# Kernel tuning notes

Hardware: AMD Instinct MI355X
Metric: run time of the kernel (lower is better)

Reference implementation:

```python
"""Hybrid streaming-encoder residual block (Hymba-style parallel head groups).

Per layer i (DEPTH layers, residual stream x of shape (BATCH, SEQ, D_MODEL)):
  x = x + 1/2 * SwiGLU_1(RMSNorm(x))                         # macaron half-step FFN
  h = RMSNorm(x); [b, c, u, q, k, v] = h @ W_in                # one combined input projection
  y_conv = b * causal_depthwise_conv3(c * u)                   # short gated conv group
  y_sb   = StickBreakingAttention(QKNorm(q), QKNorm(k), v)     # stick-breaking group
  x = x + concat([y_conv, y_sb]) @ W_out                       # one output projection
  x = x + 1/2 * SwiGLU_2(RMSNorm(x))                         # macaron half-step FFN
  x = x + sigmoid(RMSNorm(x) @ W_g) * (p[i] @ W_p)             # per-layer input embedding
Inputs: x (BATCH, SEQ, D_MODEL) f32, p (DEPTH, BATCH, SEQ, PLE_DIM) f32, stacked per-layer weights.
Output: (BATCH, SEQ, D_MODEL).
"""
import jax, jax.numpy as jnp
from jax import lax
import numpy as np

D_MODEL = 1024
BATCH = 4
SEQ = 8192
DEPTH = 1

Q_BLOCK = 128
PLE_DIM = 256
CONV_DIM = D_MODEL // 2
CONV_WIDTH = 3
SB_HEADS = 8
SB_HEAD_DIM = 64
SB_DIM = SB_HEADS * SB_HEAD_DIM
MIX_WIDTH = CONV_DIM + SB_DIM
IN_PROJ_DIM = 3 * CONV_DIM + 3 * SB_DIM
D_FF = 2816
FFN_RES = 0.5
EPS = 1e-6


def _rmsnorm(x, g):
    xf = x.astype(jnp.float32)
    y = xf * lax.rsqrt(jnp.mean(xf * xf, axis=-1, keepdims=True) + EPS)
    return (y * g.astype(jnp.float32)).astype(x.dtype)


def _swiglu(h, w_gate, w_up, w_down):
    return (jax.nn.silu(h @ w_gate) * (h @ w_up)) @ w_down


def _short_gated_conv(b, c, u, conv_w, conv_b):
    z = c * u
    rhs = conv_w[:, None, :].astype(z.dtype)
    y = lax.conv_general_dilated(
        z, rhs, window_strides=(1,), padding=[(CONV_WIDTH - 1, 0)],
        dimension_numbers=("NWC", "WIO", "NWC"), feature_group_count=CONV_DIM)
    return b * (y + conv_b.astype(z.dtype))


def _stick_breaking(q, k, v):
    S = q.shape[2]
    scale = SB_HEAD_DIM ** -0.5
    outs = []
    for t0 in range(0, S, Q_BLOCK):
        kl = t0 + Q_BLOCK
        qs = q[:, :, t0:t0 + Q_BLOCK]
        ks = k[:, :, :kl]
        vs = v[:, :, :kl]
        z = jnp.einsum("bhqd,bhkd->bhqk", qs, ks) * scale
        t_idx = t0 + jnp.arange(Q_BLOCK)[:, None]
        s_idx = jnp.arange(kl)[None, :]
        causal = s_idx < t_idx
        log_keep = jnp.where(causal, jax.nn.log_sigmoid(-z), 0.0)
        later = lax.cumsum(log_keep, axis=3, reverse=True) - log_keep
        a = jnp.where(causal, jnp.exp(jax.nn.log_sigmoid(z) + later), 0.0)
        outs.append(jnp.einsum("bhqk,bhkd->bhqd", a, vs))
    return jnp.concatenate(outs, axis=2)


def setup_inputs(seed: int = 0) -> dict:
    key = jax.random.key(seed)
    ks = jax.random.split(key, 24)
    f32 = jnp.float32

    def w(k, shape, fan_in):
        return jax.random.normal(k, shape, f32) * (fan_in ** -0.5)

    def gain(k, shape):
        return 1.0 + 0.05 * jax.random.normal(k, shape, f32)

    return {
        "x": jax.random.normal(ks[0], (BATCH, SEQ, D_MODEL), f32),
        "p": jax.random.normal(ks[1], (DEPTH, BATCH, SEQ, PLE_DIM), f32),
        "ffn1_norm": gain(ks[2], (DEPTH, D_MODEL)),
        "ffn1_w_gate": w(ks[3], (DEPTH, D_MODEL, D_FF), D_MODEL),
        "ffn1_w_up": w(ks[4], (DEPTH, D_MODEL, D_FF), D_MODEL),
        "ffn1_w_down": w(ks[5], (DEPTH, D_FF, D_MODEL), D_FF),
        "mix_norm": gain(ks[6], (DEPTH, D_MODEL)),
        "w_in": w(ks[7], (DEPTH, D_MODEL, IN_PROJ_DIM), D_MODEL),
        "conv_w": w(ks[8], (DEPTH, CONV_WIDTH, CONV_DIM), CONV_WIDTH),
        "conv_b": 0.02 * jax.random.normal(ks[9], (DEPTH, CONV_DIM), f32),
        "q_norm": gain(ks[10], (DEPTH, SB_HEAD_DIM)),
        "k_norm": gain(ks[11], (DEPTH, SB_HEAD_DIM)),
        "w_out": w(ks[12], (DEPTH, MIX_WIDTH, D_MODEL), MIX_WIDTH),
        "ffn2_norm": gain(ks[13], (DEPTH, D_MODEL)),
        "ffn2_w_gate": w(ks[14], (DEPTH, D_MODEL, D_FF), D_MODEL),
        "ffn2_w_up": w(ks[15], (DEPTH, D_MODEL, D_FF), D_MODEL),
        "ffn2_w_down": w(ks[16], (DEPTH, D_FF, D_MODEL), D_FF),
        "ple_norm": gain(ks[17], (DEPTH, D_MODEL)),
        "ple_w_gate": w(ks[18], (DEPTH, D_MODEL, D_MODEL), D_MODEL),
        "ple_w_proj": w(ks[19], (DEPTH, PLE_DIM, D_MODEL), PLE_DIM),
    }


def reference(x, p, ffn1_norm, ffn1_w_gate, ffn1_w_up, ffn1_w_down, mix_norm, w_in,
              conv_w, conv_b, q_norm, k_norm, w_out, ffn2_norm, ffn2_w_gate, ffn2_w_up,
              ffn2_w_down, ple_norm, ple_w_gate, ple_w_proj):
    B, S, _ = x.shape
    for i in range(DEPTH):
        x = x + FFN_RES * _swiglu(_rmsnorm(x, ffn1_norm[i]), ffn1_w_gate[i], ffn1_w_up[i], ffn1_w_down[i])

        h = _rmsnorm(x, mix_norm[i])
        proj = h @ w_in[i]
        b_g, c_g, u, q, k, v = jnp.split(
            proj, np.cumsum([CONV_DIM, CONV_DIM, CONV_DIM, SB_DIM, SB_DIM]).tolist(), axis=-1)

        y_conv = _short_gated_conv(b_g, c_g, u, conv_w[i], conv_b[i])

        def heads(t):
            return t.reshape(B, S, SB_HEADS, SB_HEAD_DIM).transpose(0, 2, 1, 3).astype(jnp.float32)
        qh = _rmsnorm(heads(q), q_norm[i])
        kh = _rmsnorm(heads(k), k_norm[i])
        y_sb = _stick_breaking(qh, kh, heads(v))
        y_sb = y_sb.transpose(0, 2, 1, 3).reshape(B, S, SB_DIM).astype(x.dtype)

        x = x + jnp.concatenate([y_conv, y_sb], axis=-1) @ w_out[i]

        x = x + FFN_RES * _swiglu(_rmsnorm(x, ffn2_norm[i]), ffn2_w_gate[i], ffn2_w_up[i], ffn2_w_down[i])

        gate = jax.nn.sigmoid(_rmsnorm(x, ple_norm[i]) @ ple_w_gate[i])
        x = x + gate * (p[i].astype(x.dtype) @ ple_w_proj[i])
    return x
```

## Files before the change

kernel.hip:

```cpp
#include <hip/hip_runtime.h>
#include <hip/hip_cooperative_groups.h>
#include <cstdio>
#include <cstdint>
namespace cg = cooperative_groups;
namespace pg8 {
#define PG8_LAS __attribute__((address_space(3)))
typedef unsigned short bf16_t;
typedef short bf16x8 __attribute__((ext_vector_type(8)));
typedef float f32x4 __attribute__((ext_vector_type(4)));
typedef unsigned u32x4 __attribute__((ext_vector_type(4)));
constexpr int BM = 256, BK = 64, HALF = 128, HTB = HALF * BK * 2  , STAGE_BYTES = 8 * HTB, NXCD = 8, WGM = 8;

__host__ __device__ __forceinline__ int lds_byte(int r, int c) { const int st = (r >> 4) * 2 + (c >> 5), rr = r & 15, cc = c & 31, ob = rr * 64 + cc * 2; return st * 1024 + (ob ^ (((ob >> 9) & 1) << 5)); }
__host__ __device__ __forceinline__ void stage_rc(int b, int& R, int& C) { const int st = b / 1024, sb = b % 1024, swz = sb ^ (((sb >> 9) & 1) << 5); R = (st >> 1) * 16 + swz / 64; C = (st & 1) * 32 + (swz % 64) / 2; }
__host__ __device__ __forceinline__ int perm32(int rho) { const int n = rho >> 4, i = rho & 15; return 8 * (i >> 2) + 4 * n + (i & 3); }

struct Unit { int pm, pn; };
struct Gemm { const bf16_t* A; const bf16_t* Bt; int M, N, K; };

struct StaticOrder {
    int nM, nN, nwg, G, c;
    __host__ __device__ void init(int M, int N, int G_, int c_) { nM = M / BM; nN = N / BM; nwg = nM * nN; G = G_; c = c_; }
    __host__ __device__ bool next(int i, Unit& u) const {
        const long L = (long)i * G + c; if (L >= nwg) return false;
        int wgid = (int)L; { const int q = nwg / NXCD, r = nwg % NXCD, xcd = wgid % NXCD, off = wgid / NXCD; wgid = (xcd < r ? xcd * (q + 1) : r * (q + 1) + (xcd - r) * q) + off; }
        const int nig = WGM * nN, gid = wgid / nig, fm = gid * WGM, gsz = (nM - fm) < WGM ? (nM - fm) : WGM;
        u.pm = fm + ((wgid % nig) % gsz); u.pn = (wgid % nig) / gsz; return true;
    }
    __device__ __forceinline__ void a_ready(const Unit&) const {}
    __device__ __forceinline__ void done(const Unit&) const {}
};

__device__ __forceinline__ unsigned cvt_pk_bf16(float lo, float hi) { unsigned r; asm volatile("v_cvt_pk_bf16_f32 %0, %1, %2" : "=v"(r) : "v"(lo), "v"(hi)); return r; }
typedef float f32x2 __attribute__((ext_vector_type(2)));
__device__ __forceinline__ float rs_of(float ss) { return rsqrtf(ss * (1.0f / 1024.0f) + 1e-6f); }
struct EpiSwiGLU {
    static constexpr bool PERM = true, AFTER_DRAIN = false;
    bf16_t* H; int ldh; const float* ss;
    __device__ __forceinline__ void operator()(const f32x4 (&acc)[2][2][4][2], const Unit& u, int wr, int wc, int fr, int fq) const {
        const int row0 = u.pm * BM + wr * 64 + fr, col0 = u.pn * HALF + wc * 32 + 8 * fq;
#pragma unroll
        for (int ai = 0; ai < 2; ++ai)
#pragma unroll
            for (int m = 0; m < 4; ++m) {
                const int row = row0 + ai * HALF + m * 16; const float rs = rs_of(ss[row]);
                unsigned ww[4];
#pragma unroll
                for (int n = 0; n < 2; ++n) { const f32x4 g = acc[ai][0][m][n] * rs, up = acc[ai][1][m][n] * rs; f32x4 hh;
#pragma unroll
                    for (int e = 0; e < 4; ++e) hh[e] = g[e] * __builtin_amdgcn_rcpf(1.0f + __builtin_amdgcn_exp2f(-1.4426950408889634f * g[e])) * up[e];
                    ww[2 * n] = cvt_pk_bf16(hh[0], hh[1]); ww[2 * n + 1] = cvt_pk_bf16(hh[2], hh[3]); }
                *(u32x4*)(H + (size_t)row * ldh + col0) = (u32x4){ww[0], ww[1], ww[2], ww[3]};
            }
    }
};
template <bool XF32> struct EpiResid {
    static constexpr bool PERM = true, AFTER_DRAIN = false;
    const float* xold; bf16_t* xb; float* ssq; float alpha;
    __device__ __forceinline__ void operator()(const f32x4 (&acc)[2][2][4][2], const Unit& u, int wr, int wc, int fr, int fq) const {
        const int row0 = u.pm * BM + wr * 64 + fr, colb = u.pn * BM + wc * 32 + 8 * fq;
#pragma unroll
        for (int ai = 0; ai < 2; ++ai)
#pragma unroll
            for (int m = 0; m < 4; ++m) {
                const int row = row0 + ai * HALF + m * 16; float s = 0.f;
#pragma unroll
                for (int bj = 0; bj < 2; ++bj) { const size_t off = (size_t)row * 1024 + colb + bj * HALF;
                    f32x4 o0, o1;
                    if (XF32) { o0 = *(const f32x4*)(xold + off); o1 = *(const f32x4*)(xold + off + 4); }
                    else { const u32x4 pw = *(const u32x4*)(xb + off);
                        o0[0] = __uint_as_float(pw[0] << 16); o0[1] = __uint_as_float(pw[0] & 0xffff0000u); o0[2] = __uint_as_float(pw[1] << 16); o0[3] = __uint_as_float(pw[1] & 0xffff0000u);
                        o1[0] = __uint_as_float(pw[2] << 16); o1[1] = __uint_as_float(pw[2] & 0xffff0000u); o1[2] = __uint_as_float(pw[3] << 16); o1[3] = __uint_as_float(pw[3] & 0xffff0000u); }
                    const f32x4 v0 = o0 + acc[ai][bj][m][0] * alpha, v1 = o1 + acc[ai][bj][m][1] * alpha;
                    *(u32x4*)(xb + off) = (u32x4){cvt_pk_bf16(v0[0], v0[1]), cvt_pk_bf16(v0[2], v0[3]), cvt_pk_bf16(v1[0], v1[1]), cvt_pk_bf16(v1[2], v1[3])};
                    s += (v0[0] * v0[0] + v0[1] * v0[1]) + (v0[2] * v0[2] + v0[3] * v0[3]) + (v1[0] * v1[0] + v1[1] * v1[1]) + (v1[2] * v1[2] + v1[3] * v1[3]); }
                s += __shfl_xor(s, 16); s += __shfl_xor(s, 32);
                if (fq == 0) __hip_atomic_fetch_add(ssq + row, s, __ATOMIC_RELAXED, __HIP_MEMORY_SCOPE_AGENT);
            }
    }
};
struct EpiScaleBf16 {
    static constexpr bool PERM = true, AFTER_DRAIN = false;
    bf16_t* O; int ldc; const float* ss;
    __device__ __forceinline__ void operator()(const f32x4 (&acc)[2][2][4][2], const Unit& u, int wr, int wc, int fr, int fq) const {
        const int row0 = u.pm * BM + wr * 64 + fr, colb = u.pn * BM + wc * 32 + 8 * fq;
#pragma unroll
        for (int ai = 0; ai < 2; ++ai)
#pragma unroll
            for (int m = 0; m < 4; ++m) {
                const int row = row0 + ai * HALF + m * 16; const float rs = ss ? rs_of(ss[row]) : 1.0f;
#pragma unroll
                for (int bj = 0; bj < 2; ++bj) { const f32x4 v0 = acc[ai][bj][m][0] * rs, v1 = acc[ai][bj][m][1] * rs;
                    *(u32x4*)(O + (size_t)row * ldc + colb + bj * HALF) = (u32x4){cvt_pk_bf16(v0[0], v0[1]), cvt_pk_bf16(v0[2], v0[3]), cvt_pk_bf16(v1[0], v1[1]), cvt_pk_bf16(v1[2], v1[3])}; }
            }
    }
};
struct EpiPle {
    static constexpr bool PERM = true, AFTER_DRAIN = false;
    const bf16_t* xold; float* out; const bf16_t* PP; const float* ss;
    __device__ __forceinline__ void operator()(const f32x4 (&acc)[2][2][4][2], const Unit& u, int wr, int wc, int fr, int fq) const {
        const int row0 = u.pm * BM + wr * 64 + fr, colb = u.pn * BM + wc * 32 + 8 * fq;
#pragma unroll
        for (int ai = 0; ai < 2; ++ai)
#pragma unroll
            for (int m = 0; m < 4; ++m) {
                const int row = row0 + ai * HALF + m * 16; const float rs = rs_of(ss[row]) * -1.4426950408889634f;
#pragma unroll
                for (int bj = 0; bj < 2; ++bj) { const size_t off = (size_t)row * 1024 + colb + bj * HALF;
                    const u32x4 xw = *(const u32x4*)(xold + off); const u32x4 pw = *(const u32x4*)(PP + off); f32x4 o0, o1;
                    o0[0] = __uint_as_float(xw[0] << 16); o0[1] = __uint_as_float(xw[0] & 0xffff0000u); o0[2] = __uint_as_float(xw[1] << 16); o0[3] = __uint_as_float(xw[1] & 0xffff0000u);
                    o1[0] = __uint_as_float(xw[2] << 16); o1[1] = __uint_as_float(xw[2] & 0xffff0000u); o1[2] = __uint_as_float(xw[3] << 16); o1[3] = __uint_as_float(xw[3] & 0xffff0000u);
                    f32x4 p0, p1; p0[0] = __uint_as_float(pw[0] << 16); p0[1] = __uint_as_float(pw[0] & 0xffff0000u); p0[2] = __uint_as_float(pw[1] << 16); p0[3] = __uint_as_float(pw[1] & 0xffff0000u);
                    p1[0] = __uint_as_float(pw[2] << 16); p1[1] = __uint_as_float(pw[2] & 0xffff0000u); p1[2] = __uint_as_float(pw[3] << 16); p1[3] = __uint_as_float(pw[3] & 0xffff0000u);
                    f32x4 v0, v1;
#pragma unroll
                    for (int e = 0; e < 4; ++e) { v0[e] = o0[e] + __builtin_amdgcn_rcpf(1.0f + __builtin_amdgcn_exp2f(acc[ai][bj][m][0][e] * rs)) * p0[e];
                                                  v1[e] = o1[e] + __builtin_amdgcn_rcpf(1.0f + __builtin_amdgcn_exp2f(acc[ai][bj][m][1][e] * rs)) * p1[e]; }
                    *(f32x4*)(out + off) = v0; *(f32x4*)(out + off + 4) = v1; }
            }
    }
};
template <class Epi, class Sched, bool ALIGN_EPI = false, bool SP2 = false>
__device__ __forceinline__ void gemm_phase(PG8_LAS unsigned char* lds, const Gemm g, const Sched& S, const Epi& E) {
    const int tid = threadIdx.x, wid = __builtin_amdgcn_readfirstlane(tid >> 6), lane = tid & 63, wr = wid >> 2, wc = wid & 3, fr = lane & 15, fq = lane >> 4;
    const int K = g.K, nt = K / BK;
    unsigned voffA[2], voffB[2];
#pragma unroll
    for (int i = 0; i < 2; ++i) { int R, C; stage_rc(tid * 16 + i * 8192, R, C); const int Rb = Epi::PERM ? ((R & ~31) + perm32(R & 31)) : R;
        voffA[i] = (unsigned)(R * K + C) * 2u; voffB[i] = (unsigned)(Rb * K + C) * 2u; }
    const size_t kstep = (size_t)(BK * 2);
    const size_t hstep = (size_t)HALF * K * 2;
    const size_t tstep = 2 * hstep;
    const unsigned ldsw = (unsigned)wid * 1024u;
    const int aoff = lds_byte(wr * 64 + fr, fq * 8), boff = lds_byte(wc * 32 + fr, fq * 8);
#define PG8_SA(b, h) (((b) * 2 + (h)) * HTB)
#define PG8_SB(b, h) ((4 + (b) * 2 + (h)) * HTB)
#define PG8_STAGE(bufoff, gbase, voff) do { _Pragma("unroll") for (int _i = 0; _i < 2; ++_i) \
        __builtin_amdgcn_global_load_lds((const unsigned*)((const char*)(gbase) + (voff)[_i]), (PG8_LAS unsigned*)(lds + (bufoff) + ldsw + _i * 8192), 16, 0, 0); } while (0)
#define PG8_LDA(dst, b, h) do { _Pragma("unroll") for (int m = 0; m < 4; ++m) _Pragma("unroll") for (int k = 0; k < 2; ++k) dst[m][k] = *(const PG8_LAS bf16x8*)(lds + PG8_SA(b, h) + aoff + m * 2048 + k * 1024); } while (0)
#define PG8_LDB(dst, b, h) do { _Pragma("unroll") for (int n = 0; n < 2; ++n) _Pragma("unroll") for (int k = 0; k < 2; ++k) dst[n][k] = *(const PG8_LAS bf16x8*)(lds + PG8_SB(b, h) + boff + n * 2048 + k * 1024); } while (0)
#define PG8_MMA(ai, bj, At, Bt) do { __builtin_amdgcn_s_setprio(1); _Pragma("unroll") for (int m = 0; m < 4; ++m) _Pragma("unroll") for (int n = 0; n < 2; ++n) _Pragma("unroll") for (int k = 0; k < 2; ++k) \
        acc[ai][bj][m][n] = __builtin_amdgcn_mfma_f32_16x16x32_bf16(Bt[n][k], At[m][k], acc[ai][bj][m][n], 0, 0, 0); __builtin_amdgcn_s_setprio(0); } while (0)
#define PG8_WAIT_V(n) asm volatile("s_waitcnt vmcnt(" #n ")" ::: "memory")
#define PG8_WAIT_L(n) asm volatile("s_waitcnt lgkmcnt(" #n ")" ::: "memory")
#define PG8_BAR __builtin_amdgcn_s_barrier()
#define PG8_SCHED __builtin_amdgcn_sched_barrier(0)
    Unit cur, nxt; int ui = 0;
    if (!S.next(0, cur)) return;
    f32x4 acc[2][2][4][2];
#pragma unroll
    for (int a = 0; a < 2; ++a)
#pragma unroll
        for (int b = 0; b < 2; ++b)
#pragma unroll
            for (int m = 0; m < 4; ++m)
#pragma unroll
                for (int n = 0; n < 2; ++n) acc[a][b][m][n] = (f32x4){0.f, 0.f, 0.f, 0.f};
    bf16x8 At[4][2], B0[2][2], B1[2][2];
    const char* cA = (const char*)g.A + (size_t)cur.pm * tstep; const char* cB = (const char*)g.Bt + (size_t)cur.pn * tstep;
    S.a_ready(cur);
    if constexpr (SP2) {
// ... 160 lines not shown
    asm volatile("s_waitcnt vmcnt(0)" ::: "memory");
    __syncthreads();
    if (threadIdx.x == 0) {
        unsigned* bar = b.bar;
        __builtin_amdgcn_s_waitcnt(0);
        unsigned nloc = b.st[0], nx = b.st[1];
        if (nloc == 0u) { xcd_barrier_complete(bar, b.x, nloc, nx); b.st[0] = nloc; b.st[1] = nx; }
        const unsigned old = xb_add(&bar[XB_XSUB(b.x)], 1u);
        const unsigned gen = old / nloc;
        if (old + 1u == (gen + 1u) * nloc) {
            __builtin_amdgcn_fence(__ATOMIC_RELEASE, "agent");
            asm volatile("s_waitcnt vmcnt(0)" ::: "memory");
            const unsigned og = xb_add(&bar[XB_TOP], 1u);
            const unsigned tg = og / nx;
            if (og + 1u == (tg + 1u) * nx) xb_add(&bar[XB_TOPGEN], 1u);
            else XB_SPIN(xb_ld(&bar[XB_TOPGEN]) == tg, bar);
            __builtin_amdgcn_fence(__ATOMIC_ACQUIRE, "agent");
            xb_add(&bar[XB_XGEN(b.x)], 1u);
            asm volatile("s_waitcnt vmcnt(0)" ::: "memory");
        } else {
            XB_SPIN(xb_ld(&bar[XB_XGEN(b.x)]) == gen, bar);
            __builtin_amdgcn_fence(__ATOMIC_ACQUIRE, "agent");
            asm volatile("s_waitcnt vmcnt(0)" ::: "memory");
        }
    }
    __syncthreads();
}

constexpr size_t WS_BAR = 768 * 1024;
struct Args { const float* in[20]; float* out; unsigned char* ws; int ph_lo, ph_hi; };

__device__ __forceinline__ void tr_item(const float* __restrict__ W, int K, int N, const float* __restrict__ gain, bf16* __restrict__ WT, int dst_row0, LAS float* scr, int k0, int n0, int lane) {
    float w[32]; const float* wp = W + (size_t)(k0 + (lane >> 5)) * N + n0 + (lane & 31);
#pragma unroll
    for (int i = 0; i < 32; ++i) w[i] = wp[(size_t)(2 * i) * N];
    if (gain) {
#pragma unroll
        for (int i = 0; i < 32; ++i) w[i] *= gain[k0 + 2 * i + (lane >> 5)];
    }
#pragma unroll
    for (int i = 0; i < 32; ++i) scr[(2 * i + (lane >> 5)) * 33 + (lane & 31)] = w[i];
    LDS_WAIT(); asm volatile("" ::: "memory");
    const int c = lane & 7;
#pragma unroll
    for (int j = 0; j < 4; ++j) { const int n = (lane >> 3) + 8 * j; const LAS float* s = scr + (8 * c) * 33 + n;
        v4u o; o.x = pk2(s[0 * 33], s[1 * 33]); o.y = pk2(s[2 * 33], s[3 * 33]); o.z = pk2(s[4 * 33], s[5 * 33]); o.w = pk2(s[6 * 33], s[7 * 33]);
        *(v4u*)(WT + (size_t)(dst_row0 + n) * K + k0 + 8 * c) = o; }
    LDS_WAIT(); asm volatile("" ::: "memory");
}
__device__ __forceinline__ bool tr_matrix(int& r, const float* W, int K, int N, const float* gain, bf16* WT, int mode, LAS float* scr, int lane) {
    const int nblk = N / 32, items = (K / 64) * nblk;
    if (r >= items) { r -= items; return false; }
    const int kb = r / nblk, nb = r % nblk, n0 = 32 * nb;
    const int dst = mode == 0 ? n0 : (256 * (n0 >> 7) + (n0 & 127) + (mode == 2 ? 128 : 0));
    tr_item(W, K, N, gain, WT, dst, scr, 64 * kb, n0, lane);
    return true;
}
__device__ __forceinline__ void p0_prep(const Args& a, LAS unsigned char* lds, int gw, int NGW, int lane, int wave) {
    unsigned char* ws = a.ws;
    LAS float* scr = (LAS float*)(lds + wave * 16384);
    constexpr int I_GU = (D / 64) * (FF / 32), I_DN = (FF / 64) * (D / 32), I_IN = (D / 64) * (NPROJ / 32), I_SQ = (D / 64) * (D / 32), I_PP = (PLE / 64) * (D / 32);
    constexpr int NITEMS = 4 * I_GU + 2 * I_DN + I_IN + 2 * I_SQ + I_PP;
    for (int it = gw; it < NITEMS; it += NGW) {
        int r = it;
        if (tr_matrix(r, a.in[3], D, FF, a.in[2], (bf16*)(ws + WS_W1GU), 1, scr, lane)) continue;
        if (tr_matrix(r, a.in[4], D, FF, a.in[2], (bf16*)(ws + WS_W1GU), 2, scr, lane)) continue;
        if (tr_matrix(r, a.in[14], D, FF, a.in[13], (bf16*)(ws + WS_W2GU), 1, scr, lane)) continue;
        if (tr_matrix(r, a.in[15], D, FF, a.in[13], (bf16*)(ws + WS_W2GU), 2, scr, lane)) continue;
        if (tr_matrix(r, a.in[5], FF, D, nullptr, (bf16*)(ws + WS_W1D), 0, scr, lane)) continue;
        if (tr_matrix(r, a.in[16], FF, D, nullptr, (bf16*)(ws + WS_W2D), 0, scr, lane)) continue;
        if (tr_matrix(r, a.in[7], D, NPROJ, a.in[6], (bf16*)(ws + WS_WIN), 0, scr, lane)) continue;
        if (tr_matrix(r, a.in[12], D, D, nullptr, (bf16*)(ws + WS_WOUT), 0, scr, lane)) continue;
        if (tr_matrix(r, a.in[18], D, D, a.in[17], (bf16*)(ws + WS_WPG), 0, scr, lane)) continue;
        tr_matrix(r, a.in[19], PLE, D, nullptr, (bf16*)(ws + WS_WPP), 0, scr, lane);
    }
    const float* __restrict__ x = a.in[0]; bf16* __restrict__ XB = (bf16*)(ws + WS_XB); float* __restrict__ ss1 = (float*)(ws + WS_CTL);
    for (int m0 = gw * 4; m0 < M; m0 += NGW * 4) {
        f32x4 v[4][4];
#pragma unroll
        for (int r = 0; r < 4; ++r)
#pragma unroll
            for (int j = 0; j < 4; ++j) v[r][j] = ((const f32x4*)(x + (size_t)(m0 + r) * D) + lane)[64 * j];
#pragma unroll
        for (int r = 0; r < 4; ++r) { float s = 0.f;
#pragma unroll
            for (int j = 0; j < 4; ++j) s += (v[r][j].x * v[r][j].x + v[r][j].y * v[r][j].y) + (v[r][j].z * v[r][j].z + v[r][j].w * v[r][j].w);
            s = wave_sum(s);
            unsigned long long* o8 = (unsigned long long*)(XB + (size_t)(m0 + r) * D) + lane;
#pragma unroll
            for (int j = 0; j < 4; ++j) o8[64 * j] = (unsigned long long)pk2(v[r][j].x, v[r][j].y) | ((unsigned long long)pk2(v[r][j].z, v[r][j].w) << 32);
            if (lane == 0) ss1[m0 + r] = s; }
    }
    const float* __restrict__ p = a.in[1]; bf16* __restrict__ PB = (bf16*)(ws + WS_PB);
    for (int i0 = gw * 64 + lane; i0 < M * PLE / 8; i0 += NGW * 64 * 4) {
        f32x4 v0[4], v1[4];
#pragma unroll
        for (int r = 0; r < 4; ++r) { const size_t i = (size_t)i0 + (size_t)r * NGW * 64; v0[r] = *(const f32x4*)(p + i * 8); v1[r] = *(const f32x4*)(p + i * 8 + 4); }
#pragma unroll
        for (int r = 0; r < 4; ++r) { const size_t i = (size_t)i0 + (size_t)r * NGW * 64; *(v4u*)(PB + i * 8) = (v4u){pk2(v0[r].x, v0[r].y), pk2(v0[r].z, v0[r].w), pk2(v1[r].x, v1[r].y), pk2(v1[r].z, v1[r].w)}; }
    }
}

__device__ __forceinline__ void unpack8(const v4u w, float (&f)[8]) { f[0] = bflo(w.x); f[1] = bfhi(w.x); f[2] = bflo(w.y); f[3] = bfhi(w.y); f[4] = bflo(w.z); f[5] = bfhi(w.z); f[6] = bflo(w.w); f[7] = bfhi(w.w); }
__device__ __forceinline__ v4u pack8(const float (&f)[8]) { return (v4u){pk2(f[0], f[1]), pk2(f[2], f[3]), pk2(f[4], f[5]), pk2(f[6], f[7])}; }
__device__ __forceinline__ void p4_mixprep(const Args& a, int gw, int NGW, int lane) {
    bf16* PROJ = (bf16*)(a.ws + WS_HID); bf16* YMIX = (bf16*)(a.ws + WS_YMIX);
    const float* cw = a.in[8]; const float* cbp = a.in[9]; const float* gq = a.in[10]; const float* gk = a.in[11];
    float w0[8], w1[8], w2[8], cb[8], gqv[8], gkv[8];
#pragma unroll
    for (int i = 0; i < 8; ++i) { w0[i] = cw[8 * lane + i]; w1[i] = cw[CONVD + 8 * lane + i]; w2[i] = cw[2 * CONVD + 8 * lane + i]; cb[i] = cbp[8 * lane + i];
        gqv[i] = gq[(lane & 7) * 8 + i] * QSC; gkv[i] = gk[(lane & 7) * 8 + i]; }
    for (int ch = gw; ch < M / 16; ch += NGW) {
        const int r0 = ch * 16; float z1[8], z2[8];
        if ((r0 & (SEQ - 1)) == 0) {
#pragma unroll
            for (int i = 0; i < 8; ++i) { z1[i] = 0.f; z2[i] = 0.f; }
        } else {
            float c[8], u[8];
            const bf16* pr = PROJ + (size_t)(r0 - 1) * NPROJ + 8 * lane; unpack8(*(const v4u*)(pr + 512), c); unpack8(*(const v4u*)(pr + 1024), u);
#pragma unroll
            for (int i = 0; i < 8; ++i) z1[i] = c[i] * u[i];
            pr -= NPROJ; unpack8(*(const v4u*)(pr + 512), c); unpack8(*(const v4u*)(pr + 1024), u);
#pragma unroll
            for (int i = 0; i < 8; ++i) z2[i] = c[i] * u[i];
        }
        for (int r = r0; r < r0 + 16; ++r) {
            bf16* pr = PROJ + (size_t)r * NPROJ + 8 * lane;
            float b[8], c[8], u[8], q[8], k[8], y[8];
            unpack8(*(const v4u*)(pr), b); unpack8(*(const v4u*)(pr + 512), c); unpack8(*(const v4u*)(pr + 1024), u);
            unpack8(*(const v4u*)(pr + 1536), q); unpack8(*(const v4u*)(pr + 2048), k);
#pragma unroll
            for (int i = 0; i < 8; ++i) { const float z0 = c[i] * u[i]; y[i] = b[i] * (w0[i] * z2[i] + w1[i] * z1[i] + w2[i] * z0 + cb[i]); z2[i] = z1[i]; z1[i] = z0; }
            *(v4u*)(YMIX + (size_t)r * D + 8 * lane) = pack8(y);
            float sq = 0.f, sk = 0.f;
#pragma unroll
            for (int i = 0; i < 8; ++i) { sq += q[i] * q[i]; sk += k[i] * k[i]; }
            sq += __shfl_xor(sq, 1); sq += __shfl_xor(sq, 2); sq += __shfl_xor(sq, 4);
            sk += __shfl_xor(sk, 1); sk += __shfl_xor(sk, 2); sk += __shfl_xor(sk, 4);
            const float rq = rsqrtf(sq * (1.0f / 64.0f) + 1e-6f), rk = rsqrtf(sk * (1.0f / 64.0f) + 1e-6f);
#pragma unroll
            for (int i = 0; i < 8; ++i) { q[i] *= rq * gqv[i]; k[i] *= rk * gkv[i]; }
            *(v4u*)(pr + 1536) = pack8(q); *(v4u*)(pr + 2048) = pack8(k);
        }
    }
}

__device__ __forceinline__ void p5_attn_naive(const Args& a, int tid) {
    const bf16* PROJ = (const bf16*)(a.ws + WS_HID); bf16* YMIX = (bf16*)(a.ws + WS_YMIX);
    for (int un = blockIdx.x; un < 512; un += gridDim.x) {
        const int bh = un & 31, r = un >> 5, qq = r < 8 ? r : 23 - r, b = bh >> 3, h = bh & 7;
        const int t = qq * 512 + tid;
        const bf16* base = PROJ + (size_t)b * SEQ * NPROJ + h * HD;
        float q[64], o[64];
#pragma unroll
        for (int c = 0; c < 8; ++c) { float f[8]; unpack8(*(const v4u*)(base + (size_t)t * NPROJ + 1536 + 8 * c), f);
#pragma unroll
            for (int e = 0; e < 8; ++e) { q[8 * c + e] = f[e]; o[8 * c + e] = 0.f; } }
        float carry = 0.f;
        for (int j = qq * 512 + 511; j >= 0; --j) {
            const bf16* kr = base + (size_t)j * NPROJ + 2048; float z = 0.f;
#pragma unroll
            for (int c = 0; c < 8; ++c) { float f[8]; unpack8(*(const v4u*)(kr + 8 * c), f);
#pragma unroll
                for (int e = 0; e < 8; ++e) z += q[8 * c + e] * f[e]; }
            const bool act = j < t;
            const float sp = fmaxf(z, 0.f) + __logf(1.0f + __expf(-fabsf(z)));
            const float av = act ? __expf(z - sp + carry) : 0.f;
            carry -= act ? sp : 0.f;
            const bf16* vr = kr + 512;
#pragma unroll
            for (int c = 0; c < 8; ++c) { float f[8]; unpack8(*(const v4u*)(vr + 8 * c), f);
#pragma unroll
                for (int e = 0; e < 8; ++e) o[8 * c + e] += av * f[e]; }
        }
        bf16* orow = YMIX + (size_t)(b * SEQ + t) * D + 512 + h * HD;
#pragma unroll
        for (int c = 0; c < 8; ++c) { float f[8];
#pragma unroll
            for (int e = 0; e < 8; ++e) f[e] = o[8 * c + e];
            *(v4u*)(orow + 8 * c) = pack8(f); }
    }
}

namespace sba {
using bf16x8 = __attribute__((ext_vector_type(8))) short;
using s16x4 = __attribute__((ext_vector_type(4))) short;
using f32x16 = __attribute__((ext_vector_type(16))) float;
typedef short v4i16_t __attribute__((ext_vector_type(4)));
typedef float f32x2_t __attribute__((ext_vector_type(2))); typedef __bf16 bf16x2_t __attribute__((ext_vector_type(2)));
typedef __attribute__((address_space(3))) const char* lds_cptr;
constexpr int SLOTB = 8192, LDS_K = 0, LDS_V = 3 * SLOTB, LDS_FLG = 6 * SLOTB;
constexpr float CARRY_DEAD = 1e-30f;
__device__ __forceinline__ void glds16(const void* gsrc, unsigned lds_dst) { unsigned keep;
    asm volatile("s_mov_b32 %0, m0\n\ts_mov_b32 m0, %2\n\ts_nop 0\n\tglobal_load_lds_dwordx4 %1, off\n\ts_mov_b32 m0, %0" : "=&s"(keep) : "v"(gsrc), "s"(lds_dst) : "memory"); }
__device__ __forceinline__ unsigned cvtpk_s(float lo, float hi) { f32x2_t v = {lo, hi}; bf16x2_t b = __builtin_convertvector(v, bf16x2_t); return __builtin_bit_cast(unsigned, b); }
__device__ __forceinline__ s16x4 vtr(lds_cptr p) { return __builtin_bit_cast(s16x4, __builtin_amdgcn_ds_read_tr16_b64_v4i16((__attribute__((address_space(3))) v4i16_t*)p)); }
// ... 83 lines not shown
    float carry = 1.0f;
    SBA_WAIT_BAR();
    f32x16 pA0, pA1, pB0, pB1;
    { const f32x16 zero16 = f32x16{};
#pragma unroll
      for (int d0 = 0; d0 < 4; ++d0) {
          const bf16x8 b0 = *(const __attribute__((address_space(3))) bf16x8*)(c.kp0 + d0 * 2048);
          const bf16x8 b1 = *(const __attribute__((address_space(3))) bf16x8*)(c.kp0 + d0 * 2048 + 512);
          pA0 = SBA_MFMA(b0, qr[d0], d0 ? pA0 : zero16); pA1 = SBA_MFMA(b1, qr[d0], d0 ? pA1 : zero16);
      }
      band_mask(pA0, pA1, 3, c.qrel, hi); }
    for (int t = NT - 1; t > 0; t -= 2) {
        if (!step(c, t, pA0, pA1, pB0, pB1, o, qr, carry)) break;
        if (!step(c, t - 1, pB0, pB1, pA0, pA1, o, qr, carry)) break;
    }
    unsigned short* Ow = YMIX + (rowbase + q0 + wid * 32) * D + 512 + hd * 64;
#pragma unroll
    for (int r = 0; r < 16; ++r) { const int orow = (r & 3) + 8 * (r >> 2) + 4 * hi;
#pragma unroll
        for (int d0 = 0; d0 < 2; ++d0) Ow[(size_t)orow * D + d0 * 32 + r32] = (unsigned short)(cvtpk_s(o[d0][r], 0.f) & 0xffffu); }
}
__device__ __forceinline__ void phase(const unsigned short* PROJ, unsigned short* YMIX, char* shm) {
    const int G = gridDim.x, bx = blockIdx.x; const int vcu = (G % 8 == 0) ? (bx % 8) * (G / 8) + bx / 8 : bx;
    for (int v = vcu; v < 256; v += G) { const int bh = v >> 3, s = v & 7;
#pragma unroll 1
        for (int i = 0; i < 4; ++i) { const int qb = (i == 0) ? 31 - s : (i == 1) ? 16 + s : (i == 2) ? 15 - s : s; unit(bh >> 3, bh & 7, qb, PROJ, YMIX, shm); } }
}
}

__global__ void __launch_bounds__(NWAVES * 64, 2) mk_fwd(Args args) {
    extern __shared__ __attribute__((aligned(16))) unsigned char lds_raw[];
    LAS unsigned char* lds = (LAS unsigned char*)lds_raw;
    const int tid = threadIdx.x, lane = tid & 63, wave = __builtin_amdgcn_readfirstlane(tid >> 6);
    const int G = gridDim.x, gw = blockIdx.x * NWAVES + wave, NGW = G * NWAVES;
    unsigned char* ws = args.ws;
    float* ss1 = (float*)(ws + WS_CTL); float* ss2 = ss1 + M; float* ss3 = ss2 + M; float* ss4 = ss3 + M;
    bf16* XB = (bf16*)(ws + WS_XB); bf16* PB = (bf16*)(ws + WS_PB); bf16* HID = (bf16*)(ws + WS_HID); bf16* PROJ = HID; bf16* YMIX = (bf16*)(ws + WS_YMIX); bf16* PP = (bf16*)(ws + WS_PP);
    const int lo = args.ph_lo, hi = args.ph_hi;
    volatile LAS unsigned* MISC = (volatile LAS unsigned*)(lds + 131072);
    if (tid < 32) MISC[tid] = 0u;
    __syncthreads();
    XcdBarrier bar; bar.bar = (unsigned*)(ws + WS_BAR); bar.x = 0; bar.st = nullptr;
    if (hi - lo > 1) bar = xcd_barrier_post((unsigned*)(ws + WS_BAR), MISC + 8);
#define IN(k) (lo <= (k) && (k) < hi)
#define SEAM(k) do { if (IN(k) && IN((k) + 1)) { if ((k) == 0) cg::this_grid().sync(); else xcd_barrier(bar); } } while (0)
    typedef pg8::StaticOrder SO;
    if (IN(0)) { p0_prep(args, lds, gw, NGW, lane, wave); } SEAM(0);
    if (IN(1)) {
        { pg8::Gemm g{XB, (const bf16*)(ws + WS_W1GU), M, 2 * FF, D}; SO S; S.init(M, 2 * FF, G, (int)blockIdx.x); pg8::EpiSwiGLU E{HID, FF, ss1};
          pg8::gemm_phase<pg8::EpiSwiGLU, SO, true, true>(lds, g, S, E); }
        { pg8::Gemm g{PB, (const bf16*)(ws + WS_WPP), M, D, PLE}; SO S; S.init(M, D, G, (int)blockIdx.x); pg8::EpiScaleBf16 E{PP, D, nullptr};
          pg8::gemm_phase<pg8::EpiScaleBf16, SO, true, true>(lds, g, S, E); }
    } SEAM(1);
    if (IN(2)) { pg8::Gemm g{HID, (const bf16*)(ws + WS_W1D), M, D, FF}; SO S; S.init(M, D, G, (int)blockIdx.x); pg8::EpiResid<true> E{args.in[0], XB, ss2, 0.5f};
        pg8::gemm_phase<pg8::EpiResid<true>, SO, true, true>(lds, g, S, E); } SEAM(2);
    if (IN(3)) { pg8::Gemm g{XB, (const bf16*)(ws + WS_WIN), M, NPROJ, D}; SO S; S.init(M, NPROJ, G, (int)blockIdx.x); pg8::EpiScaleBf16 E{PROJ, NPROJ, ss2};
        pg8::gemm_phase<pg8::EpiScaleBf16, SO, true, true>(lds, g, S, E); } SEAM(3);
    if (IN(4)) { p4_mixprep(args, gw, NGW, lane); } SEAM(4);
    if (IN(5)) { if (ATTN_NAIVE) p5_attn_naive(args, tid); else sba::phase(PROJ, YMIX, (char*)lds_raw); } SEAM(5);
    if (IN(6)) { pg8::Gemm g{YMIX, (const bf16*)(ws + WS_WOUT), M, D, D}; SO S; S.init(M, D, G, (int)blockIdx.x); pg8::EpiResid<false> E{nullptr, XB, ss3, 1.0f};
        pg8::gemm_phase<pg8::EpiResid<false>, SO, true, true>(lds, g, S, E); } SEAM(6);
    if (IN(7)) { pg8::Gemm g{XB, (const bf16*)(ws + WS_W2GU), M, 2 * FF, D}; SO S; S.init(M, 2 * FF, G, (int)blockIdx.x); pg8::EpiSwiGLU E{HID, FF, ss3};
        pg8::gemm_phase<pg8::EpiSwiGLU, SO, true, true>(lds, g, S, E); } SEAM(7);
    if (IN(8)) { pg8::Gemm g{HID, (const bf16*)(ws + WS_W2D), M, D, FF}; SO S; S.init(M, D, G, (int)blockIdx.x); pg8::EpiResid<false> E{nullptr, XB, ss4, 0.5f};
        pg8::gemm_phase<pg8::EpiResid<false>, SO, true, true>(lds, g, S, E); } SEAM(8);
    if (IN(9)) { pg8::Gemm g{XB, (const bf16*)(ws + WS_WPG), M, D, D}; SO S; S.init(M, D, G, (int)blockIdx.x); pg8::EpiPle E{XB, args.out, PP, ss4};
        pg8::gemm_phase<pg8::EpiPle, SO, true, true>(lds, g, S, E); }
#undef IN
#undef SEAM
}

extern "C" void kernel_launch(void* const* d_in, const int* in_sizes, int n_in, void* d_out, int out_size, void* d_ws, size_t ws_size, hipStream_t stream) {
    static int grid = 0;
    if (grid == 0) {
        if (n_in != 20 || out_size != M * D || ws_size < WS_END) { fprintf(stderr, "kernel_launch: unexpected shapes (n_in %d out %d ws %zu)\n", n_in, out_size, ws_size); grid = -1; return; }
        int dev = 0, cus = 0, per_cu = 0;
        if (hipGetDevice(&dev) != hipSuccess || hipDeviceGetAttribute(&cus, hipDeviceAttributeMultiprocessorCount, dev) != hipSuccess) { grid = -1; return; }
        if (hipFuncSetAttribute((const void*)mk_fwd, hipFuncAttributeMaxDynamicSharedMemorySize, LDS_BYTES) != hipSuccess) { fprintf(stderr, "kernel_launch: hipFuncSetAttribute failed\n"); grid = -1; return; }
        if (hipOccupancyMaxActiveBlocksPerMultiprocessor(&per_cu, (const void*)mk_fwd, NWAVES * 64, LDS_BYTES) != hipSuccess || per_cu < 1) { fprintf(stderr, "kernel_launch: occupancy query says %d\n", per_cu); per_cu = 1; }
        (void)hipGetLastError();
        grid = cus;
    }
    if (grid < 0) return;
    (void)hipMemsetAsync((char*)d_ws + WS_CTL, 0, CTL_ZERO_BYTES, stream);
    Args a{};
    for (int i = 0; i < 20; ++i) a.in[i] = (const float*)d_in[i];
    a.out = (float*)d_out; a.ws = (unsigned char*)d_ws;
#if MK_ONE_LAUNCH
    a.ph_lo = 0; a.ph_hi = N_PHASES;
    void* kargs[] = {&a};
    hipError_t e = hipLaunchCooperativeKernel((const void*)mk_fwd, dim3(grid), dim3(NWAVES * 64), kargs, LDS_BYTES, stream);
    if (e != hipSuccess) fprintf(stderr, "kernel_launch: cooperative launch failed: %s\n", hipGetErrorString(e));
#else
    for (int ph = 0; ph < N_PHASES; ++ph) for (int rep = 0; rep < 1 + ((PROBE_DUP >> ph) & 1); ++rep) { a.ph_lo = ph; a.ph_hi = ph + 1; hipLaunchKernelGGL(mk_fwd, dim3(grid), dim3(NWAVES * 64), LDS_BYTES, stream, a); }
#endif
}
```

Before: 1.588 ms.

## Fuse QK-norm into projection epilogue, merge conv into attention phase

Weight columns for the N-tiled GEMMs are re-permuted so each wave owns 64 contiguous output columns. This lets the projection epilogue compute the per-head QK RMSNorm in registers with a cross-lane reduction. The separate mix-prep phase and its grid barrier are removed, and the short gated conv now runs after attention in the same phase. Epilogue stores become nontemporal, and the FFN1 residual reads the bf16 residual instead of the f32 input. The risks are correctness of the new column permutation and extra rounding from the bf16 residual read.

```diff
diff --git a/kernel.hip b/kernel.hip
--- a/kernel.hip
+++ b/kernel.hip
@@ -50,7 +50,7 @@
 #pragma unroll
                     for (int e = 0; e < 4; ++e) hh[e] = g[e] * __builtin_amdgcn_rcpf(1.0f + __builtin_amdgcn_exp2f(-1.4426950408889634f * g[e])) * up[e];
                     ww[2 * n] = cvt_pk_bf16(hh[0], hh[1]); ww[2 * n + 1] = cvt_pk_bf16(hh[2], hh[3]); }
-                *(u32x4*)(H + (size_t)row * ldh + col0) = (u32x4){ww[0], ww[1], ww[2], ww[3]};
+                __builtin_nontemporal_store((u32x4){ww[0], ww[1], ww[2], ww[3]}, (u32x4*)(H + (size_t)row * ldh + col0));
             }
     }
 };
@@ -58,14 +58,14 @@
     static constexpr bool PERM = true, AFTER_DRAIN = false;
     const float* xold; bf16_t* xb; float* ssq; float alpha;
     __device__ __forceinline__ void operator()(const f32x4 (&acc)[2][2][4][2], const Unit& u, int wr, int wc, int fr, int fq) const {
-        const int row0 = u.pm * BM + wr * 64 + fr, colb = u.pn * BM + wc * 32 + 8 * fq;
+        const int row0 = u.pm * BM + wr * 64 + fr, colb = u.pn * BM + wc * 64 + 8 * fq;
 #pragma unroll
         for (int ai = 0; ai < 2; ++ai)
 #pragma unroll
             for (int m = 0; m < 4; ++m) {
                 const int row = row0 + ai * HALF + m * 16; float s = 0.f;
 #pragma unroll
-                for (int bj = 0; bj < 2; ++bj) { const size_t off = (size_t)row * 1024 + colb + bj * HALF;
+                for (int bj = 0; bj < 2; ++bj) { const size_t off = (size_t)row * 1024 + colb + bj * 32;
                     f32x4 o0, o1;
                     if (XF32) { o0 = *(const f32x4*)(xold + off); o1 = *(const f32x4*)(xold + off + 4); }
                     else { const u32x4 pw = *(const u32x4*)(xb + off);
@@ -83,7 +83,7 @@
     static constexpr bool PERM = true, AFTER_DRAIN = false;
     bf16_t* O; int ldc; const float* ss;
     __device__ __forceinline__ void operator()(const f32x4 (&acc)[2][2][4][2], const Unit& u, int wr, int wc, int fr, int fq) const {
-        const int row0 = u.pm * BM + wr * 64 + fr, colb = u.pn * BM + wc * 32 + 8 * fq;
+        const int row0 = u.pm * BM + wr * 64 + fr, colb = u.pn * BM + wc * 64 + 8 * fq;
 #pragma unroll
         for (int ai = 0; ai < 2; ++ai)
 #pragma unroll
@@ -91,7 +91,47 @@
                 const int row = row0 + ai * HALF + m * 16; const float rs = ss ? rs_of(ss[row]) : 1.0f;
 #pragma unroll
                 for (int bj = 0; bj < 2; ++bj) { const f32x4 v0 = acc[ai][bj][m][0] * rs, v1 = acc[ai][bj][m][1] * rs;
-                    *(u32x4*)(O + (size_t)row * ldc + colb + bj * HALF) = (u32x4){cvt_pk_bf16(v0[0], v0[1]), cvt_pk_bf16(v0[2], v0[3]), cvt_pk_bf16(v1[0], v1[1]), cvt_pk_bf16(v1[2], v1[3])}; }
+                    __builtin_nontemporal_store((u32x4){cvt_pk_bf16(v0[0], v0[1]), cvt_pk_bf16(v0[2], v0[3]), cvt_pk_bf16(v1[0], v1[1]), cvt_pk_bf16(v1[2], v1[3])}, (u32x4*)(O + (size_t)row * ldc + colb + bj * 32)); }
+            }
+    }
+};
+struct EpiProj {
+    static constexpr bool PERM = true, AFTER_DRAIN = false;
+    bf16_t* O; const float* ss; const float* gq; const float* gk; float qsc;
+    __device__ __forceinline__ void operator()(const f32x4 (&acc)[2][2][4][2], const Unit& u, int wr, int wc, int fr, int fq) const {
+        const int row0 = u.pm * BM + wr * 64 + fr, colb = u.pn * BM + wc * 64 + 8 * fq;
+        const int sec = u.pn >> 1; const bool qk = (sec == 3) || (sec == 4);
+        f32x4 g[2][2];
+        if (qk) { const float* gp = sec == 3 ? gq : gk; const float sc = sec == 3 ? qsc : 1.0f;
+#pragma unroll
+            for (int bj = 0; bj < 2; ++bj)
+#pragma unroll
+                for (int n = 0; n < 2; ++n) g[bj][n] = *(const f32x4*)(gp + 32 * bj + 8 * fq + 4 * n) * sc; }
+#pragma unroll
+        for (int ai = 0; ai < 2; ++ai)
+#pragma unroll
+            for (int m = 0; m < 4; ++m) {
+                const int row = row0 + ai * HALF + m * 16; const float rs = rs_of(ss[row]);
+                f32x4 v[2][2];
+#pragma unroll
+                for (int bj = 0; bj < 2; ++bj)
+#pragma unroll
+                    for (int n = 0; n < 2; ++n) v[bj][n] = acc[ai][bj][m][n] * rs;
+                if (qk) { float s = 0.f;
+#pragma unroll
+                    for (int bj = 0; bj < 2; ++bj)
+#pragma unroll
+                        for (int n = 0; n < 2; ++n) s += (v[bj][n][0] * v[bj][n][0] + v[bj][n][1] * v[bj][n][1]) + (v[bj][n][2] * v[bj][n][2] + v[bj][n][3] * v[bj][n][3]);
+                    s += __shfl_xor(s, 16); s += __shfl_xor(s, 32);
+                    const float r = rsqrtf(s * (1.0f / 64.0f) + 1e-6f);
+#pragma unroll
+                    for (int bj = 0; bj < 2; ++bj)
+#pragma unroll
+                        for (int n = 0; n < 2; ++n) v[bj][n] = v[bj][n] * g[bj][n] * r; }
+#pragma unroll
+                for (int bj = 0; bj < 2; ++bj)
+                    __builtin_nontemporal_store((u32x4){cvt_pk_bf16(v[bj][0][0], v[bj][0][1]), cvt_pk_bf16(v[bj][0][2], v[bj][0][3]), cvt_pk_bf16(v[bj][1][0], v[bj][1][1]), cvt_pk_bf16(v[bj][1][2], v[bj][1][3])},
+                                                (u32x4*)(O + (size_t)row * 3072 + colb + bj * 32));
             }
     }
 };
@@ -99,14 +139,14 @@
     static constexpr bool PERM = true, AFTER_DRAIN = false;
     const bf16_t* xold; float* out; const bf16_t* PP; const float* ss;
     __device__ __forceinline__ void operator()(const f32x4 (&acc)[2][2][4][2], const Unit& u, int wr, int wc, int fr, int fq) const {
-        const int row0 = u.pm * BM + wr * 64 + fr, colb = u.pn * BM + wc * 32 + 8 * fq;
+        const int row0 = u.pm * BM + wr * 64 + fr, colb = u.pn * BM + wc * 64 + 8 * fq;
 #pragma unroll
         for (int ai = 0; ai < 2; ++ai)
 #pragma unroll
             for (int m = 0; m < 4; ++m) {
                 const int row = row0 + ai * HALF + m * 16; const float rs = rs_of(ss[row]) * -1.4426950408889634f;
 #pragma unroll
-                for (int bj = 0; bj < 2; ++bj) { const size_t off = (size_t)row * 1024 + colb + bj * HALF;
+                for (int bj = 0; bj < 2; ++bj) { const size_t off = (size_t)row * 1024 + colb + bj * 32;
                     const u32x4 xw = *(const u32x4*)(xold + off); const u32x4 pw = *(const u32x4*)(PP + off); f32x4 o0, o1;
                     o0[0] = __uint_as_float(xw[0] << 16); o0[1] = __uint_as_float(xw[0] & 0xffff0000u); o0[2] = __uint_as_float(xw[1] << 16); o0[3] = __uint_as_float(xw[1] & 0xffff0000u);
                     o1[0] = __uint_as_float(xw[2] << 16); o1[1] = __uint_as_float(xw[2] & 0xffff0000u); o1[2] = __uint_as_float(xw[3] << 16); o1[3] = __uint_as_float(xw[3] & 0xffff0000u);
@@ -373,7 +413,7 @@
     const int nblk = N / 32, items = (K / 64) * nblk;
     if (r >= items) { r -= items; return false; }
     const int kb = r / nblk, nb = r % nblk, n0 = 32 * nb;
-    const int dst = mode == 0 ? n0 : (256 * (n0 >> 7) + (n0 & 127) + (mode == 2 ? 128 : 0));
+    const int dst = mode == 3 ? (256 * (n0 >> 8) + 128 * ((n0 >> 5) & 1) + 32 * ((n0 >> 6) & 3)) : (256 * (n0 >> 7) + (n0 & 127) + (mode == 2 ? 128 : 0));
     tr_item(W, K, N, gain, WT, dst, scr, 64 * kb, n0, lane);
     return true;
 }
@@ -388,12 +428,12 @@
         if (tr_matrix(r, a.in[4], D, FF, a.in[2], (bf16*)(ws + WS_W1GU), 2, scr, lane)) continue;
         if (tr_matrix(r, a.in[14], D, FF, a.in[13], (bf16*)(ws + WS_W2GU), 1, scr, lane)) continue;
         if (tr_matrix(r, a.in[15], D, FF, a.in[13], (bf16*)(ws + WS_W2GU), 2, scr, lane)) continue;
-        if (tr_matrix(r, a.in[5], FF, D, nullptr, (bf16*)(ws + WS_W1D), 0, scr, lane)) continue;
-        if (tr_matrix(r, a.in[16], FF, D, nullptr, (bf16*)(ws + WS_W2D), 0, scr, lane)) continue;
-        if (tr_matrix(r, a.in[7], D, NPROJ, a.in[6], (bf16*)(ws + WS_WIN), 0, scr, lane)) continue;
-        if (tr_matrix(r, a.in[12], D, D, nullptr, (bf16*)(ws + WS_WOUT), 0, scr, lane)) continue;
-        if (tr_matrix(r, a.in[18], D, D, a.in[17], (bf16*)(ws + WS_WPG), 0, scr, lane)) continue;
-        tr_matrix(r, a.in[19], PLE, D, nullptr, (bf16*)(ws + WS_WPP), 0, scr, lane);
+        if (tr_matrix(r, a.in[5], FF, D, nullptr, (bf16*)(ws + WS_W1D), 3, scr, lane)) continue;
+        if (tr_matrix(r, a.in[16], FF, D, nullptr, (bf16*)(ws + WS_W2D), 3, scr, lane)) continue;
+        if (tr_matrix(r, a.in[7], D, NPROJ, a.in[6], (bf16*)(ws + WS_WIN), 3, scr, lane)) continue;
+        if (tr_matrix(r, a.in[12], D, D, nullptr, (bf16*)(ws + WS_WOUT), 3, scr, lane)) continue;
+        if (tr_matrix(r, a.in[18], D, D, a.in[17], (bf16*)(ws + WS_WPG), 3, scr, lane)) continue;
+        tr_matrix(r, a.in[19], PLE, D, nullptr, (bf16*)(ws + WS_WPP), 3, scr, lane);
     }
     const float* __restrict__ x = a.in[0]; bf16* __restrict__ XB = (bf16*)(ws + WS_XB); float* __restrict__ ss1 = (float*)(ws + WS_CTL);
     for (int m0 = gw * 4; m0 < M; m0 += NGW * 4) {
@@ -424,45 +464,32 @@
 
 __device__ __forceinline__ void unpack8(const v4u w, float (&f)[8]) { f[0] = bflo(w.x); f[1] = bfhi(w.x); f[2] = bflo(w.y); f[3] = bfhi(w.y); f[4] = bflo(w.z); f[5] = bfhi(w.z); f[6] = bflo(w.w); f[7] = bfhi(w.w); }
 __device__ __forceinline__ v4u pack8(const float (&f)[8]) { return (v4u){pk2(f[0], f[1]), pk2(f[2], f[3]), pk2(f[4], f[5]), pk2(f[6], f[7])}; }
-__device__ __forceinline__ void p4_mixprep(const Args& a, int gw, int NGW, int lane) {
-    bf16* PROJ = (bf16*)(a.ws + WS_HID); bf16* YMIX = (bf16*)(a.ws + WS_YMIX);
-    const float* cw = a.in[8]; const float* cbp = a.in[9]; const float* gq = a.in[10]; const float* gk = a.in[11];
-    float w0[8], w1[8], w2[8], cb[8], gqv[8], gkv[8];
-#pragma unroll
-    for (int i = 0; i < 8; ++i) { w0[i] = cw[8 * lane + i]; w1[i] = cw[CONVD + 8 * lane + i]; w2[i] = cw[2 * CONVD + 8 * lane + i]; cb[i] = cbp[8 * lane + i];
-        gqv[i] = gq[(lane & 7) * 8 + i] * QSC; gkv[i] = gk[(lane & 7) * 8 + i]; }
-    for (int ch = gw; ch < M / 16; ch += NGW) {
-        const int r0 = ch * 16; float z1[8], z2[8];
-        if ((r0 & (SEQ - 1)) == 0) {
-#pragma unroll
-            for (int i = 0; i < 8; ++i) { z1[i] = 0.f; z2[i] = 0.f; }
-        } else {
-            float c[8], u[8];
-            const bf16* pr = PROJ + (size_t)(r0 - 1) * NPROJ + 8 * lane; unpack8(*(const v4u*)(pr + 512), c); unpack8(*(const v4u*)(pr + 1024), u);
-#pragma unroll
-            for (int i = 0; i < 8; ++i) z1[i] = c[i] * u[i];
-            pr -= NPROJ; unpack8(*(const v4u*)(pr + 512), c); unpack8(*(const v4u*)(pr + 1024), u);
-#pragma unroll
-            for (int i = 0; i < 8; ++i) z2[i] = c[i] * u[i];
-        }
-        for (int r = r0; r < r0 + 16; ++r) {
-            bf16* pr = PROJ + (size_t)r * NPROJ + 8 * lane;
-            float b[8], c[8], u[8], q[8], k[8], y[8];
-            unpack8(*(const v4u*)(pr), b); unpack8(*(const v4u*)(pr + 512), c); unpack8(*(const v4u*)(pr + 1024), u);
-            unpack8(*(const v4u*)(pr + 1536), q); unpack8(*(const v4u*)(pr + 2048), k);
+__device__ __forceinline__ void conv_phase(const Args& a, int gw, int NGW, int lane) {
+    const bf16* __restrict__ PROJ = (const bf16*)(a.ws + WS_HID); bf16* __restrict__ YMIX = (bf16*)(a.ws + WS_YMIX);
+    const float* cw = a.in[8]; const float* cbp = a.in[9];
+    float w0[8], w1[8], w2[8], cb[8];
+#pragma unroll
+    for (int i = 0; i < 8; ++i) { w0[i] = cw[8 * lane + i]; w1[i] = cw[CONVD + 8 * lane + i]; w2[i] = cw[2 * CONVD + 8 * lane + i]; cb[i] = cbp[8 * lane + i]; }
+    for (int ch = gw; ch < M / 4; ch += NGW) {
+        const int r0 = ch * 4; const bool first = (r0 & (SEQ - 1)) == 0;
+        const bf16* pr = PROJ + (size_t)r0 * NPROJ + 8 * lane;
+        v4u bw[4], cwv[6], uw[6];
+#pragma unroll
+        for (int r = 0; r < 4; ++r) bw[r] = *(const v4u*)(pr + (size_t)r * NPROJ);
+#pragma unroll
+        for (int r = 0; r < 6; ++r) { const bool ok = r >= 2 || !first; const bf16* q = pr + ((size_t)(ok ? r : 2) - 2) * NPROJ; cwv[r] = *(const v4u*)(q + 512); uw[r] = *(const v4u*)(q + 1024); }
+        float z1[8], z2[8];
+        { float c[8], u[8]; unpack8(cwv[0], c); unpack8(uw[0], u);
+#pragma unroll
+          for (int i = 0; i < 8; ++i) z2[i] = first ? 0.f : c[i] * u[i];
+          unpack8(cwv[1], c); unpack8(uw[1], u);
+#pragma unroll
+          for (int i = 0; i < 8; ++i) z1[i] = first ? 0.f : c[i] * u[i]; }
+#pragma unroll
+        for (int r = 0; r < 4; ++r) { float b[8], c[8], u[8], y[8]; unpack8(bw[r], b); unpack8(cwv[r + 2], c); unpack8(uw[r + 2], u);
 #pragma unroll
             for (int i = 0; i < 8; ++i) { const float z0 = c[i] * u[i]; y[i] = b[i] * (w0[i] * z2[i] + w1[i] * z1[i] + w2[i] * z0 + cb[i]); z2[i] = z1[i]; z1[i] = z0; }
-            *(v4u*)(YMIX + (size_t)r * D + 8 * lane) = pack8(y);
-            float sq = 0.f, sk = 0.f;
-#pragma unroll
-            for (int i = 0; i < 8; ++i) { sq += q[i] * q[i]; sk += k[i] * k[i]; }
-            sq += __shfl_xor(sq, 1); sq += __shfl_xor(sq, 2); sq += __shfl_xor(sq, 4);
-            sk += __shfl_xor(sk, 1); sk += __shfl_xor(sk, 2); sk += __shfl_xor(sk, 4);
-            const float rq = rsqrtf(sq * (1.0f / 64.0f) + 1e-6f), rk = rsqrtf(sk * (1.0f / 64.0f) + 1e-6f);
-#pragma unroll
-            for (int i = 0; i < 8; ++i) { q[i] *= rq * gqv[i]; k[i] *= rk * gkv[i]; }
-            *(v4u*)(pr + 1536) = pack8(q); *(v4u*)(pr + 2048) = pack8(k);
-        }
+            *(v4u*)(YMIX + (size_t)(r0 + r) * D + 8 * lane) = pack8(y); }
     }
 }
 
@@ -652,12 +679,11 @@
         { pg8::Gemm g{PB, (const bf16*)(ws + WS_WPP), M, D, PLE}; SO S; S.init(M, D, G, (int)blockIdx.x); pg8::EpiScaleBf16 E{PP, D, nullptr};
           pg8::gemm_phase<pg8::EpiScaleBf16, SO, true, true>(lds, g, S, E); }
     } SEAM(1);
-    if (IN(2)) { pg8::Gemm g{HID, (const bf16*)(ws + WS_W1D), M, D, FF}; SO S; S.init(M, D, G, (int)blockIdx.x); pg8::EpiResid<true> E{args.in[0], XB, ss2, 0.5f};
-        pg8::gemm_phase<pg8::EpiResid<true>, SO, true, true>(lds, g, S, E); } SEAM(2);
-    if (IN(3)) { pg8::Gemm g{XB, (const bf16*)(ws + WS_WIN), M, NPROJ, D}; SO S; S.init(M, NPROJ, G, (int)blockIdx.x); pg8::EpiScaleBf16 E{PROJ, NPROJ, ss2};
-        pg8::gemm_phase<pg8::EpiScaleBf16, SO, true, true>(lds, g, S, E); } SEAM(3);
-    if (IN(4)) { p4_mixprep(args, gw, NGW, lane); } SEAM(4);
-    if (IN(5)) { if (ATTN_NAIVE) p5_attn_naive(args, tid); else sba::phase(PROJ, YMIX, (char*)lds_raw); } SEAM(5);
+    if (IN(2)) { pg8::Gemm g{HID, (const bf16*)(ws + WS_W1D), M, D, FF}; SO S; S.init(M, D, G, (int)blockIdx.x); pg8::EpiResid<false> E{nullptr, XB, ss2, 0.5f};
+        pg8::gemm_phase<pg8::EpiResid<false>, SO, true, true>(lds, g, S, E); } SEAM(2);
+    if (IN(3)) { pg8::Gemm g{XB, (const bf16*)(ws + WS_WIN), M, NPROJ, D}; SO S; S.init(M, NPROJ, G, (int)blockIdx.x); pg8::EpiProj E{PROJ, ss2, args.in[10], args.in[11], QSC};
+        pg8::gemm_phase<pg8::EpiProj, SO, true, true>(lds, g, S, E); } SEAM(3);
+    if (IN(5)) { if (ATTN_NAIVE) p5_attn_naive(args, tid); else sba::phase(PROJ, YMIX, (char*)lds_raw); conv_phase(args, gw, NGW, lane); } SEAM(5);
     if (IN(6)) { pg8::Gemm g{YMIX, (const bf16*)(ws + WS_WOUT), M, D, D}; SO S; S.init(M, D, G, (int)blockIdx.x); pg8::EpiResid<false> E{nullptr, XB, ss3, 1.0f};
         pg8::gemm_phase<pg8::EpiResid<false>, SO, true, true>(lds, g, S, E); } SEAM(6);
     if (IN(7)) { pg8::Gemm g{XB, (const bf16*)(ws + WS_W2GU), M, 2 * FF, D}; SO S; S.init(M, 2 * FF, G, (int)blockIdx.x); pg8::EpiSwiGLU E{HID, FF, ss3};
```

Result: faster. 1.528 ms (-3.8%).
